# Optimization experiments

Hardware: AMD Instinct MI355X
Metric: run time of the kernel (lower is better)

Reference implementation:

```python
"""One layer of a bidirectional hybrid encoder trunk with parallel head groups.

Layer (pre-RMSNorm, plain residual adds):
  x = x + 1/2 * SwiGLU_1(RMSNorm(x))                      # macaron half-step FFN
  h = RMSNorm(x); z = h @ W_in                             # one combined input projection
  z -> [q | k | v | g] (retention head group) and [p] (pooling channel groups)
  retention: rotary q/k, bidirectional multi-scale decay, chunkwise recurrent form,
             per-head RMS norm, swish(g) output gate
  pooling  : 4 channel groups, centred mean over 2/4/8/16 positions minus self,
             per-group linear map, per-channel scale
  x = x + concat(retention, pooling) @ W_out               # one output projection
  x = x + 1/2 * SwiGLU_2(RMSNorm(x))                      # macaron half-step FFN
Final RMSNorm.

Inputs: x (BATCH, SEQ, D_MODEL) float32, positions (BATCH, SEQ) int32, per-layer
weights stacked over DEPTH. Output: (BATCH, SEQ, D_MODEL).
"""
import jax, jax.numpy as jnp
from jax import lax

D_MODEL = 4096
BATCH = 1
SEQ = 16384
DEPTH = 1

MIX_DIM = D_MODEL
RET_DIM = MIX_DIM // 2
POOL_DIM = MIX_DIM - RET_DIM
RET_HEADS = 8
RET_HEAD_DIM = RET_DIM // RET_HEADS
POOL_WINDOWS = (2, 4, 8, 16)
POOL_GROUPS = len(POOL_WINDOWS)
POOL_GROUP_DIM = POOL_DIM // POOL_GROUPS
PROJ_DIM = 4 * RET_DIM + POOL_DIM
D_FF = ((8 * D_MODEL // 3 + 255) // 256) * 256
CHUNK = 128
ROPE_BASE = 10000.0
EPS = 1e-6


def _rmsnorm(x, gain):
    xf = x.astype(jnp.float32)
    y = xf * lax.rsqrt(jnp.mean(xf * xf, axis=-1, keepdims=True) + EPS)
    return (y * gain.astype(jnp.float32)).astype(x.dtype)


def _swiglu(h, w_gate, w_up, w_down):
    return (jax.nn.silu(h @ w_gate) * (h @ w_up)) @ w_down


def _rotary(t, positions):
    d = t.shape[-1]
    freqs = 1.0 / (ROPE_BASE ** (jnp.arange(0, d, 2, dtype=jnp.float32) / d))
    ang = positions.astype(jnp.float32)[..., None] * freqs
    cos = jnp.cos(ang)[:, :, None, :]
    sin = jnp.sin(ang)[:, :, None, :]
    tf = t.astype(jnp.float32)
    t1, t2 = tf[..., : d // 2], tf[..., d // 2:]
    return jnp.concatenate([t1 * cos - t2 * sin, t1 * sin + t2 * cos], axis=-1)


def _retention_one_direction(q, k, v, log_gamma, include_diag):
    '''Chunkwise retention sum_{m<=n} gamma^(n-m) (q_n . k_m) v_m.
    q, k, v: (B, H, S, D) float32; log_gamma: (H,) float32 (negative).
    include_diag=False drops the m == n term.'''
    b, h, s, d = q.shape
    n_chunks = s // CHUNK

    def to_chunks(t):
        return t.reshape(b, h, n_chunks, CHUNK, t.shape[-1]).transpose(2, 0, 1, 3, 4)

    idx = jnp.arange(CHUNK, dtype=jnp.float32)
    rel = idx[:, None] - idx[None, :]
    mask = (rel >= 0) if include_diag else (rel > 0)
    lg = log_gamma[:, None, None]
    intra_decay = jnp.where(mask[None], jnp.exp(jnp.where(mask[None], rel[None], 0.0) * lg), 0.0)
    q_decay = jnp.exp((idx + 1.0)[None, :] * log_gamma[:, None])[..., None]
    k_decay = jnp.exp((CHUNK - 1.0 - idx)[None, :] * log_gamma[:, None])[..., None]
    chunk_decay = jnp.exp(CHUNK * log_gamma)[:, None, None]

    def step(state, qkv):
        qc, kc, vc = qkv
        scores = jnp.einsum('bhid,bhjd->bhij', qc, kc) * intra_decay
        inner = jnp.einsum('bhij,bhje->bhie', scores, vc)
        cross = jnp.einsum('bhid,bhde->bhie', qc * q_decay, state)
        state = state * chunk_decay + jnp.einsum('bhjd,bhje->bhde', kc * k_decay, vc)
        return state, inner + cross

    state0 = jnp.zeros((b, h, d, v.shape[-1]), jnp.float32)
    _, out = lax.scan(step, state0, (to_chunks(q), to_chunks(k), to_chunks(v)))
    return out.transpose(1, 2, 0, 3, 4).reshape(b, h, s, v.shape[-1])


def _bidirectional_retention(q, k, v, logit_fwd, logit_bwd):
    lg_f = jax.nn.log_sigmoid(logit_fwd.astype(jnp.float32))
    lg_b = jax.nn.log_sigmoid(logit_bwd.astype(jnp.float32))
    out_f = _retention_one_direction(q, k, v, lg_f, True)
    flip = lambda t: t[:, :, ::-1]
    out_b = flip(_retention_one_direction(flip(q), flip(k), flip(v), lg_b, False))
    return out_f + out_b


def _centred_mean_minus_self(p, window):
    b, s, c = p.shape
    cs = jnp.concatenate([jnp.zeros((b, 1, c), p.dtype), jnp.cumsum(p, axis=1)], axis=1)
    lo = window // 2
    hi = window - 1 - lo
    n = jnp.arange(s)
    start = jnp.clip(n - lo, 0, s)
    end = jnp.clip(n + hi + 1, 0, s)
    total = cs[:, end] - cs[:, start]
    count = (end - start).astype(p.dtype)
    return total / count[None, :, None] - p


def setup_inputs(seed: int = 0) -> dict:
    key = jax.random.key(seed)
    ks = jax.random.split(key, 24)
    f32 = jnp.float32

    def nrm(k, shape, fan_in):
        return jax.random.normal(k, shape, f32) * (fan_in ** -0.5)

    def gain(k, shape):
        return 1.0 + 0.02 * jax.random.normal(k, shape, f32)

    hh = jnp.arange(RET_HEADS, dtype=f32)
    gamma = 1.0 - jnp.exp2(-5.0 - hh)
    base_logit = jnp.log(gamma) - jnp.log1p(-gamma)

    x = jax.random.normal(ks[0], (BATCH, SEQ, D_MODEL), f32)
    positions = jnp.broadcast_to(jnp.arange(SEQ, dtype=jnp.int32)[None, :], (BATCH, SEQ))
    return {
        'x': x,
        'positions': positions,
        'ffn1_norm': gain(ks[1], (DEPTH, D_MODEL)),
        'ffn1_w_gate': nrm(ks[2], (DEPTH, D_MODEL, D_FF), D_MODEL),
        'ffn1_w_up': nrm(ks[3], (DEPTH, D_MODEL, D_FF), D_MODEL),
        'ffn1_w_down': nrm(ks[4], (DEPTH, D_FF, D_MODEL), D_FF),
        'mix_norm': gain(ks[5], (DEPTH, D_MODEL)),
        'w_in': nrm(ks[6], (DEPTH, D_MODEL, PROJ_DIM), D_MODEL),
        'ret_decay_fwd': base_logit[None] + 0.1 * jax.random.normal(ks[7], (DEPTH, RET_HEADS), f32),
        'ret_decay_bwd': base_logit[None] + 0.1 * jax.random.normal(ks[8], (DEPTH, RET_HEADS), f32),
        'ret_head_norm': gain(ks[9], (DEPTH, RET_DIM)),
        'pool_w': nrm(ks[10], (DEPTH, POOL_GROUPS, POOL_GROUP_DIM, POOL_GROUP_DIM), POOL_GROUP_DIM),
        'pool_scale': gain(ks[11], (DEPTH, POOL_DIM)),
        'w_out': nrm(ks[12], (DEPTH, MIX_DIM, D_MODEL), MIX_DIM),
        'ffn2_norm': gain(ks[13], (DEPTH, D_MODEL)),
        'ffn2_w_gate': nrm(ks[14], (DEPTH, D_MODEL, D_FF), D_MODEL),
        'ffn2_w_up': nrm(ks[15], (DEPTH, D_MODEL, D_FF), D_MODEL),
        'ffn2_w_down': nrm(ks[16], (DEPTH, D_FF, D_MODEL), D_FF),
        'final_norm': gain(ks[17], (D_MODEL,)),
    }


def reference(x, positions, ffn1_norm, ffn1_w_gate, ffn1_w_up, ffn1_w_down, mix_norm, w_in,
              ret_decay_fwd, ret_decay_bwd, ret_head_norm, pool_w, pool_scale, w_out,
              ffn2_norm, ffn2_w_gate, ffn2_w_up, ffn2_w_down, final_norm):
    b, s, _ = x.shape
    for layer in range(DEPTH):
        x = x + 0.5 * _swiglu(_rmsnorm(x, ffn1_norm[layer]), ffn1_w_gate[layer],
                              ffn1_w_up[layer], ffn1_w_down[layer])

        h = _rmsnorm(x, mix_norm[layer])
        z = h @ w_in[layer]
        q, k, v, g, p = jnp.split(z, [RET_DIM, 2 * RET_DIM, 3 * RET_DIM, 4 * RET_DIM], axis=-1)

        q = _rotary(q.reshape(b, s, RET_HEADS, RET_HEAD_DIM), positions)
        k = _rotary(k.reshape(b, s, RET_HEADS, RET_HEAD_DIM), positions) * (RET_HEAD_DIM ** -0.5)
        v = v.reshape(b, s, RET_HEADS, RET_HEAD_DIM).astype(jnp.float32)
        ret = _bidirectional_retention(q.transpose(0, 2, 1, 3), k.transpose(0, 2, 1, 3),
                                       v.transpose(0, 2, 1, 3),
                                       ret_decay_fwd[layer], ret_decay_bwd[layer])
        ret = ret.transpose(0, 2, 1, 3)
        ret = ret * lax.rsqrt(jnp.mean(ret * ret, axis=-1, keepdims=True) + EPS)
        ret = ret.reshape(b, s, RET_DIM) * ret_head_norm[layer].astype(jnp.float32)
        ret = (ret * jax.nn.silu(g.astype(jnp.float32))).astype(x.dtype)

        pf = p.astype(jnp.float32).reshape(b, s, POOL_GROUPS, POOL_GROUP_DIM)
        pooled = jnp.stack([_centred_mean_minus_self(pf[:, :, gi], w)
                            for gi, w in enumerate(POOL_WINDOWS)], axis=2)
        pool_out = jnp.einsum('bsgc,gcd->bsgd', pooled, pool_w[layer].astype(jnp.float32))
        pool_out = (pool_out.reshape(b, s, POOL_DIM) * pool_scale[layer].astype(jnp.float32)).astype(x.dtype)

        x = x + jnp.concatenate([ret, pool_out], axis=-1) @ w_out[layer]

        x = x + 0.5 * _swiglu(_rmsnorm(x, ffn2_norm[layer]), ffn2_w_gate[layer],
                              ffn2_w_up[layer], ffn2_w_down[layer])
    return _rmsnorm(x, final_norm)
```

## Files before the change

### kernel.hip

```cpp
#include <hip/hip_runtime.h>
#include <cstdio>
#include <cstdint>

namespace pg8 {
#define PG8_LAS __attribute__((address_space(3)))
typedef unsigned short bf16_t;
typedef short bf16x8 __attribute__((ext_vector_type(8)));
typedef float f32x4 __attribute__((ext_vector_type(4)));
typedef unsigned u32x4 __attribute__((ext_vector_type(4)));
constexpr int BM = 256, BK = 64, HALF = 128, HTB = HALF * BK * 2  , STAGE_BYTES = 8 * HTB, NXCD = 8, WGM = 8;

__host__ __device__ __forceinline__ int lds_byte(int r, int c) { const int st = (r >> 4) * 2 + (c >> 5), rr = r & 15, cc = c & 31, ob = rr * 64 + cc * 2; return st * 1024 + (ob ^ (((ob >> 9) & 1) << 5)); }
__host__ __device__ __forceinline__ void stage_rc(int b, int& R, int& C) { const int st = b / 1024, sb = b % 1024, swz = sb ^ (((sb >> 9) & 1) << 5); R = (st >> 1) * 16 + swz / 64; C = (st & 1) * 32 + (swz % 64) / 2; }
__host__ __device__ __forceinline__ int perm32(int rho) { const int n = rho >> 4, i = rho & 15; return 8 * (i >> 2) + 4 * n + (i & 3); }

struct Unit { int pm, pn, z; };
struct Gemm { const bf16_t* A; const bf16_t* Bt; int lda, ldb, K; };

struct SchedGrid {
    int nM, nN, nwg, G, c; size_t astep, bstep;
    __device__ __forceinline__ void init(int nM_, int nN_, int G_, int c_, int lda, int ldb) { nM = nM_; nN = nN_; nwg = nM * nN; G = G_; c = c_; astep = (size_t)BM * lda * 2; bstep = (size_t)BM * ldb * 2; }
    __device__ __forceinline__ bool next(int i, Unit& u) const {
        const long L = (long)i * G + c; if (L >= nwg) return false;
        int wgid = (int)L; { const int q = nwg / NXCD, r = nwg % NXCD, xcd = wgid % NXCD, off = wgid / NXCD; wgid = (xcd < r ? xcd * (q + 1) : r * (q + 1) + (xcd - r) * q) + off; }
// ... 55 lines not shown
            const bool last = (t == nt - 2);
            const char* a1 = cA + (size_t)(t + 1) * kstep;
            const char* a2 = last ? nA : cA + (size_t)(t + 2) * kstep; const char* b2 = last ? nB : cB + (size_t)(t + 2) * kstep;
            const char* a3 = a2 + kstep; const char* b3 = b2 + kstep;
            PG8_LDB(B0, 0, 0); PG8_LDB(B1, 0, 1); PG8_SCHED; PG8_LDA(At, 0, 0); PG8_STAGE(PG8_SA(1, 1), a1 + hstepA, voffA);
            PG8_WAIT_V(8); PG8_WAIT_L(0); PG8_BAR; PG8_MMA(0, 0, At, B0); PG8_MMA(0, 1, At, B1); PG8_BAR; PG8_SCHED;
            PG8_LDA(At, 0, 1); PG8_STAGE(PG8_SB(0, 0), b2, voffB); PG8_STAGE(PG8_SB(0, 1), b2 + hstepB, voffB); PG8_STAGE(PG8_SA(0, 0), a2, voffA);
            PG8_WAIT_V(8); PG8_WAIT_L(0); PG8_BAR; PG8_MMA(1, 0, At, B0); PG8_MMA(1, 1, At, B1); PG8_BAR; PG8_SCHED;
            PG8_LDB(B0, 1, 0); PG8_LDB(B1, 1, 1); PG8_SCHED; PG8_LDA(At, 1, 0); PG8_STAGE(PG8_SA(0, 1), a2 + hstepA, voffA);
            PG8_WAIT_V(8); PG8_WAIT_L(0); PG8_BAR; PG8_MMA(0, 0, At, B0); PG8_MMA(0, 1, At, B1); PG8_BAR; PG8_SCHED;
            PG8_LDA(At, 1, 1); PG8_STAGE(PG8_SB(1, 0), b3, voffB); PG8_STAGE(PG8_SB(1, 1), b3 + hstepB, voffB); PG8_STAGE(PG8_SA(1, 0), a3, voffA);
            PG8_WAIT_V(8); PG8_WAIT_L(0); PG8_BAR; PG8_MMA(1, 0, At, B0); PG8_MMA(1, 1, At, B1); PG8_BAR; PG8_SCHED;
        }
        if (wr == 0) PG8_BAR;
        { int fr2 = fr, fq2 = fq; asm volatile("" : "+v"(fr2), "+v"(fq2));
          E(acc, cur, wr, wc, fr2, fq2); }
        if (!has_next) break;
#pragma unroll
        for (int a = 0; a < 2; ++a)
#pragma unroll
            for (int b = 0; b < 2; ++b)
#pragma unroll
                for (int m = 0; m < 4; ++m)
#pragma unroll
                    for (int n = 0; n < 2; ++n) acc[a][b][m][n] = (f32x4){0.f, 0.f, 0.f, 0.f};
        cur = nxt; cA = nA; cB = nB; ++ui;
        if (wr == 1) PG8_BAR;
    }
    PG8_WAIT_V(0);
    PG8_BAR;
#undef PG8_SA
#undef PG8_SB
#undef PG8_STAGE
#undef PG8_LDA
#undef PG8_LDB
#undef PG8_MMA
#undef PG8_WAIT_V
#undef PG8_WAIT_L
#undef PG8_BAR
#undef PG8_SCHED
}
}

constexpr int NWAVES = 8;
constexpr int S_ = 16384, DM = 4096, FF = 11008, PROJ = 10240, RD = 2048, NH = 8, HD = 256, CH = 256, NCH = S_ / CH, PD = 2048;
constexpr float EPS = 1e-6f;
constexpr int KCAT = 768;

constexpr size_t MiB = 1u << 20;
constexpr size_t WS_CTL = 0, CTL_ZERO_BYTES = 1 * MiB;
constexpr size_t WS_TAB = 1 * MiB;
constexpr size_t WS_CS = 2 * MiB;
constexpr size_t WS_WPOOL = 18 * MiB;
constexpr size_t WS_WIN = 20 * MiB, WS_WOUT = 100 * MiB, WS_WGU2 = 132 * MiB, WS_WD2 = 304 * MiB;
constexpr size_t WS_XB = 390 * MiB;
constexpr size_t WS_WGU1 = 518 * MiB, WS_WD1 = 690 * MiB, WS_ACT = 776 * MiB;
constexpr size_t WS_QROW = 518 * MiB, WS_KROW = 582 * MiB, WS_KDT = 646 * MiB  , WS_GS = 774 * MiB, WS_PB = 838 * MiB, WS_POOLED = 902 * MiB;
constexpr size_t WS_ACAT = 966 * MiB, WS_BCAT = 1158 * MiB, WS_END = 1350 * MiB;
constexpr size_t WS_MIX = 1350 * MiB, WS_END2 = 1478 * MiB;
static_assert(WS_WIN + (size_t)PROJ * DM * 2 <= WS_WOUT && WS_WOUT + (size_t)DM * DM * 2 <= WS_WGU2 && WS_WGU2 + (size_t)2 * FF * DM * 2 <= WS_WD2 && WS_WD2 + (size_t)DM * FF * 2 <= WS_XB, "weights map");
static_assert(WS_XB + (size_t)S_ * DM * 2 <= WS_WGU1 && WS_WGU1 + (size_t)2 * FF * DM * 2 <= WS_WD1 && WS_WD1 + (size_t)DM * FF * 2 <= WS_ACT && WS_ACT + (size_t)S_ * FF * 2 <= WS_END, "ffn map");
static_assert(WS_ACAT + (size_t)NH * S_ * KCAT * 2 <= WS_BCAT && WS_BCAT + (size_t)NH * NCH * HD * KCAT * 2 <= WS_END && WS_POOLED + (size_t)S_ * PD * 2 <= WS_ACAT, "mixer map");
constexpr int CW_BAR = 4096;
constexpr int CW_RSQ = 16384;

constexpr int RING_OFF = 0, RING_BYTES = 131072;
constexpr int LDS_BYTES = 147456;
constexpr int EPI_SCR_OFF = 135168;
constexpr int MISC_OFF = LDS_BYTES - 256;
constexpr int TR_LD = 65, TR_BYTES = 64 * TR_LD * 4;
static_assert(NWAVES * TR_BYTES <= EPI_SCR_OFF + 4096 && EPI_SCR_OFF + 4096 <= MISC_OFF, "LDS map");

#define GAS __attribute__((address_space(1)))
#define LAS __attribute__((address_space(3)))
typedef unsigned short bf16;
typedef unsigned v4u __attribute__((ext_vector_type(4)));
typedef unsigned v2u __attribute__((ext_vector_type(2)));
typedef float f32x4 __attribute__((ext_vector_type(4)));
typedef GAS unsigned gu32;
#define RLX_AGENT __ATOMIC_RELAXED, __HIP_MEMORY_SCOPE_AGENT
#define LDS_WAIT() asm volatile("s_waitcnt lgkmcnt(0)" ::: "memory")
#define VM_WAIT() asm volatile("s_waitcnt vmcnt(0)" ::: "memory")
__device__ __forceinline__ unsigned f2bf(float f) { unsigned u = __builtin_bit_cast(unsigned, f); return (u + 0x7fffu + ((u >> 16) & 1u)) >> 16; }
__device__ __forceinline__ unsigned pk2(float lo, float hi) { return pg8::cvt_pk_bf16(lo, hi); }
__device__ __forceinline__ float bf2f(unsigned h) { return __builtin_bit_cast(float, h << 16); }
__device__ __forceinline__ float fast_exp2(float x) { return __builtin_amdgcn_exp2f(x); }
__device__ __forceinline__ float silu_f(float x) { return x * __builtin_amdgcn_rcpf(1.0f + fast_exp2(-1.4426950408889634f * x)); }
__device__ __forceinline__ float log2_sigmoid(float x) { return -log1pf(expf(-x)) * 1.4426950408889634f; }

#define XB_TMO      128
#define XB_XCNT(j)  (256  + 64 * (j))
#define XB_XSUB(j)  (1280 + 64 * (j))
#define XB_XGEN(j)  (2304 + 64 * (j))
#define XB_TOP      3328
#define XB_TOPGEN   3392
#define XCD_BAR_WORDS 3456
#define XB_SPIN_CAP (1u << 18)

__device__ __forceinline__ unsigned xb_ld(unsigned* p)              { return __hip_atomic_load(p, __ATOMIC_RELAXED, __HIP_MEMORY_SCOPE_AGENT); }
__device__ __forceinline__ unsigned xb_add(unsigned* p, unsigned v) { return __hip_atomic_fetch_add(p, v, __ATOMIC_RELAXED, __HIP_MEMORY_SCOPE_AGENT); }
__device__ __forceinline__ unsigned xb_xcc_id() { return (unsigned)__builtin_amdgcn_s_getreg((3 << 11) | 20) & 0xFu; }
#define XB_SPIN(cond, bar) do { unsigned _sp = 0; while (cond) { __builtin_amdgcn_s_sleep(1); \
    if ((++_sp & 255u) == 0u) { if (xb_ld(&(bar)[XB_TMO])) break; if (_sp > XB_SPIN_CAP) { atomicAdd(&(bar)[XB_TMO], 1u); break; } } } } while (0)

struct XcdBarrier {
    unsigned* bar; unsigned x;
    volatile LAS unsigned* st;
};
__device__ __forceinline__ XcdBarrier xcd_barrier_post(unsigned* bar, volatile LAS unsigned* st) {
    XcdBarrier b; b.bar = bar; b.x = xb_xcc_id(); b.st = st;
    if (threadIdx.x == 0) (void)xb_add(&bar[XB_XCNT(b.x)], 1u);
    return b;
}
__device__ __forceinline__ void xcd_barrier_complete(unsigned* bar, unsigned x, unsigned& nloc, unsigned& nx) {
    const unsigned G = gridDim.x * gridDim.y * gridDim.z;
    unsigned sum, cnt, mine, sp = 0u;
    for (;;) {
        sum = 0u; cnt = 0u; mine = 0u;
#pragma unroll
        for (unsigned j = 0; j < 16; ++j) { const unsigned c = xb_ld(&bar[XB_XCNT(j)]); sum += c; cnt += (c > 0u) ? 1u : 0u; mine = (j == x) ? c : mine; }
        if (sum == G) break;
        __builtin_amdgcn_s_sleep(1);
        if ((++sp & 255u) == 0u) { if (xb_ld(&bar[XB_TMO])) break; if (sp > XB_SPIN_CAP) { atomicAdd(&bar[XB_TMO], 1u); break; } }
    }
    nloc = mine > 0u ? mine : 1u; nx = cnt > 0u ? cnt : 1u;
}
__device__ __forceinline__ void xcd_barrier(const XcdBarrier& b) {
    asm volatile("s_waitcnt vmcnt(0)" ::: "memory");
    __syncthreads();
    if (threadIdx.x == 0) {
        unsigned* bar = b.bar;
        __builtin_amdgcn_s_waitcnt(0);
        unsigned nloc = b.st[0], nx = b.st[1];
        if (nloc == 0u) { xcd_barrier_complete(bar, b.x, nloc, nx); b.st[0] = nloc; b.st[1] = nx; }
        const unsigned old = xb_add(&bar[XB_XSUB(b.x)], 1u);
        const unsigned gen = old / nloc;
        if (old + 1u == (gen + 1u) * nloc) {
            __builtin_amdgcn_fence(__ATOMIC_RELEASE, "agent");
            asm volatile("s_waitcnt vmcnt(0)" ::: "memory");
            const unsigned og = xb_add(&bar[XB_TOP], 1u);
            const unsigned tg = og / nx;
            if (og + 1u == (tg + 1u) * nx) xb_add(&bar[XB_TOPGEN], 1u);
            else XB_SPIN(xb_ld(&bar[XB_TOPGEN]) == tg, bar);
            __builtin_amdgcn_fence(__ATOMIC_ACQUIRE, "agent");
            xb_add(&bar[XB_XGEN(b.x)], 1u);
            asm volatile("s_waitcnt vmcnt(0)" ::: "memory");
        } else {
            XB_SPIN(xb_ld(&bar[XB_XGEN(b.x)]) == gen, bar);
            __builtin_amdgcn_fence(__ATOMIC_ACQUIRE, "agent");
            asm volatile("s_waitcnt vmcnt(0)" ::: "memory");
        }
    }
    __syncthreads();
}

using pg8::Unit;
typedef pg8::f32x4 accv;

__device__ __forceinline__ v4u pack8(const accv& v0, const accv& v1) { v4u w; w.x = pk2(v0[0], v0[1]); w.y = pk2(v0[2], v0[3]); w.z = pk2(v1[0], v1[1]); w.w = pk2(v1[2], v1[3]); return w; }

struct EpiGateUp {
    static constexpr bool PERM = true;
    const float* rowsq; bf16* act;
    __device__ __forceinline__ void operator()(const accv (&acc)[2][2][4][2], const Unit& u, int wr, int wc, int fr, int fq) const {
        const int row0 = u.pm * 256 + wr * 64 + fr, col0 = u.pn * 128 + wc * 32 + 8 * fq;
#pragma unroll
// ... 158 lines not shown
            for (int n = 0; n < 2; ++n) sc[bj][n] = *(const accv*)(pscale + colp + bj * 128 + 4 * n);
#pragma unroll
        for (int ai = 0; ai < 2; ++ai)
#pragma unroll
            for (int m = 0; m < 4; ++m) { bf16* rp = mix + (size_t)(row0 + ai * 128 + m * 16) * DM + RD + colp;
#pragma unroll
                for (int bj = 0; bj < 2; ++bj) *(v4u*)(rp + bj * 128) = pack8(acc[ai][bj][m][0] * sc[bj][0], acc[ai][bj][m][1] * sc[bj][1]); }
    }
};

struct EpiOut {
    static constexpr bool PERM = true;
    const float* hnorm; const bf16* gs; bf16* mix; LAS float* scr;
    __device__ __forceinline__ void operator()(const accv (&acc)[2][2][4][2], const Unit& u, int wr, int wc, int fr, int fq) const {
        const int h = u.pn, c = u.pm; const int i0 = wr * 64 + fr, e0 = wc * 32 + 8 * fq;
#pragma unroll
        for (int ai = 0; ai < 2; ++ai)
#pragma unroll
            for (int m = 0; m < 4; ++m) { float ss = 0.f;
#pragma unroll
                for (int bj = 0; bj < 2; ++bj)
#pragma unroll
                    for (int n = 0; n < 2; ++n) { const accv x = acc[ai][bj][m][n]; ss += (x[0] * x[0] + x[1] * x[1]) + (x[2] * x[2] + x[3] * x[3]); }
                ss += __shfl_xor(ss, 16); ss += __shfl_xor(ss, 32);
                if (fq == 0) scr[(i0 + ai * 128 + m * 16) * 4 + wc] = ss; }
        asm volatile("s_waitcnt lgkmcnt(0)" ::: "memory"); __builtin_amdgcn_s_barrier(); asm volatile("" ::: "memory");
        accv hn[2][2];
#pragma unroll
        for (int bj = 0; bj < 2; ++bj)
#pragma unroll
            for (int n = 0; n < 2; ++n) hn[bj][n] = *(const accv*)(hnorm + h * 256 + bj * 128 + e0 + 4 * n);
#pragma unroll
        for (int ai = 0; ai < 2; ++ai)
#pragma unroll
            for (int m = 0; m < 4; ++m) { const int i = i0 + ai * 128 + m * 16; const accv p = *(const LAS accv*)(scr + i * 4);
                const float rn = 1.0f / sqrtf(((p[0] + p[1]) + (p[2] + p[3])) * (1.0f / HD) + EPS);
                const size_t o = (size_t)(c * 256 + i) * RD + h * 256 + e0;
#pragma unroll
                for (int bj = 0; bj < 2; ++bj) { const v4u gv = *(const v4u*)(gs + o + bj * 128);
                    accv g0, g1; g0[0] = bf2f(gv.x & 0xffffu); g0[1] = bf2f(gv.x >> 16); g0[2] = bf2f(gv.y & 0xffffu); g0[3] = bf2f(gv.y >> 16);
                    g1[0] = bf2f(gv.z & 0xffffu); g1[1] = bf2f(gv.z >> 16); g1[2] = bf2f(gv.w & 0xffffu); g1[3] = bf2f(gv.w >> 16);
                    *(v4u*)(mix + (size_t)(c * 256 + i) * DM + h * 256 + bj * 128 + e0) = pack8(acc[ai][bj][m][0] * rn * hn[bj][0] * g0, acc[ai][bj][m][1] * rn * hn[bj][1] * g1); } }
        asm volatile("s_waitcnt lgkmcnt(0)" ::: "memory"); __builtin_amdgcn_s_barrier(); asm volatile("" ::: "memory");
    }
};

struct SchedKV {
    int G, c;
    __device__ __forceinline__ bool next(int i, Unit& u) const { const int L = i * G + c; if (L >= NH * NCH * 2) return false; u.z = L & 1; u.pm = (L >> 1) & (NCH - 1); u.pn = L >> 7; return true; }
    __device__ __forceinline__ size_t a_off(const Unit& u) const { return ((size_t)(u.pn * NCH + u.pm) * 256 * KCAT) * 2; }
    __device__ __forceinline__ size_t b_off(const Unit& u) const { return ((size_t)u.z * RD * S_ + (size_t)u.pn * 256 * S_ + (size_t)u.pm * 256) * 2; }
};
struct SchedS {
    int G, c;
    __device__ __forceinline__ bool next(int i, Unit& u) const { const int L = i * G + c; if (L >= NH * NCH) return false; u.z = 0; u.pm = L & (NCH - 1); u.pn = L >> 6; return true; }
    __device__ __forceinline__ size_t a_off(const Unit& u) const { return ((size_t)u.pm * 256 * RD + (size_t)u.pn * 256) * 2; }
    __device__ __forceinline__ size_t b_off(const Unit& u) const { return a_off(u); }
};
struct SchedPool {
    int G, c;
    __device__ __forceinline__ bool next(int i, Unit& u) const { const int L = i * G + c; if (L >= NCH * 8) return false; u.z = 0; u.pn = L & 7; u.pm = L >> 3; return true; }
    __device__ __forceinline__ size_t a_off(const Unit& u) const { return ((size_t)u.pm * 256 * PD + (size_t)(u.pn >> 1) * 512) * 2; }
    __device__ __forceinline__ size_t b_off(const Unit& u) const { return ((size_t)u.pn * 256 * 512) * 2; }
};
struct SchedOut {
    int G, c;
    __device__ __forceinline__ bool next(int i, Unit& u) const { const int L = i * G + c; if (L >= NH * NCH) return false; u.z = 0; u.pm = L & (NCH - 1); u.pn = L >> 6; return true; }
    __device__ __forceinline__ size_t a_off(const Unit& u) const { return (((size_t)u.pn * S_ + (size_t)u.pm * 256) * KCAT) * 2; }
    __device__ __forceinline__ size_t b_off(const Unit& u) const { return ((size_t)(u.pn * NCH + u.pm) * 256 * KCAT) * 2; }
};

struct Frame {
    LAS unsigned char* lds;
    volatile LAS unsigned* MISC;
    int tid, lane, wave, G;
};

__device__ __forceinline__ float wave_sum(float v) {
#pragma unroll
    for (int o = 1; o < 64; o <<= 1) v += __shfl_xor(v, o);
    return v;
}

__device__ __forceinline__ void tr_item(const float* __restrict__ W, int K, int N, const float* __restrict__ gain, bf16* WT, int blk, int dblk, int doff, LAS float* scr, int item, int lane) {
    const int nblk = N / 64, kb = item / nblk, nb = item % nblk, k0 = 64 * kb, n0 = 64 * nb;
    const int lr = lane >> 4, lc = (lane & 15) * 4;
    f32x4 v[16];
#pragma unroll
    for (int i = 0; i < 16; ++i) v[i] = *(const f32x4*)(W + (size_t)(k0 + lr + 4 * i) * N + n0 + lc);
#pragma unroll
    for (int i = 0; i < 16; ++i) { const int kk = lr + 4 * i; const float gsc = gain ? gain[k0 + kk] : 1.0f; LAS float* d = scr + kk * TR_LD + lc;
        d[0] = v[i][0] * gsc; d[1] = v[i][1] * gsc; d[2] = v[i][2] * gsc; d[3] = v[i][3] * gsc; }
    LDS_WAIT(); asm volatile("" ::: "memory");
    const int cc = lane & 7;
    const int drow0 = (n0 / blk) * dblk + doff + (n0 % blk);
#pragma unroll
    for (int j = 0; j < 8; ++j) { const int n = (lane >> 3) + 8 * j; const LAS float* s = scr + (8 * cc) * TR_LD + n;
        v4u o; o.x = pk2(s[0 * TR_LD], s[1 * TR_LD]); o.y = pk2(s[2 * TR_LD], s[3 * TR_LD]); o.z = pk2(s[4 * TR_LD], s[5 * TR_LD]); o.w = pk2(s[6 * TR_LD], s[7 * TR_LD]);
        *(v4u*)(WT + (size_t)(drow0 + n) * K + k0 + 8 * cc) = o; }
    LDS_WAIT(); asm volatile("" ::: "memory");
}
__device__ __forceinline__ void tr_matrix(Frame& F, const float* W, int K, int N, const float* gain, bf16* WT, int blk, int dblk, int doff) {
    LAS float* scr = (LAS float*)(F.lds + F.wave * TR_BYTES);
    const int gw = blockIdx.x * NWAVES + F.wave, NGW = F.G * NWAVES, nitems = (K / 64) * (N / 64);
    for (int it = gw; it < nitems; it += NGW) tr_item(W, K, N, gain, WT, blk, dblk, doff, scr, it, F.lane);
}

struct Args { const float* in[19]; const int* pos; float* out; unsigned char* ws; int ph_lo, ph_hi; };
static_assert(sizeof(Args) == 19 * 8 + 8 + 8 + 8 + 8, "Args has no padding");

enum { IN_X = 0, IN_POS = 1, IN_F1N = 2, IN_F1G = 3, IN_F1U = 4, IN_F1D = 5, IN_MIXN = 6, IN_WIN = 7, IN_DECF = 8, IN_DECB = 9, IN_HNORM = 10, IN_POOLW = 11, IN_PSCALE = 12,
       IN_WOUT = 13, IN_F2N = 14, IN_F2G = 15, IN_F2U = 16, IN_F2D = 17, IN_FINN = 18 };
constexpr int NPHASE = 11;
#ifndef MK_DUP
#define MK_DUP (-1)
#endif
#ifndef MK_PHASE_MASK
#define MK_PHASE_MASK 0x7ff
#endif

typedef const __attribute__((address_space(4))) Args* KArgs;
__device__ __forceinline__ KArgs kargs() { KArgs p = (KArgs)__builtin_amdgcn_kernarg_segment_ptr(); asm volatile("" : "+s"(p)); return p; }
#define GP(T, p) ((T*)(GAS T*)(p))
__device__ __forceinline__ void grid_sync(Frame& F) {
    KArgs ap = kargs(); XcdBarrier b; b.bar = (unsigned*)(GP(unsigned char, ap->ws) + WS_CTL) + CW_BAR; b.x = xb_xcc_id(); b.st = F.MISC + 8; xcd_barrier(b);
}

__global__ void __launch_bounds__(NWAVES * 64, 2) fwd_kernel(Args args) {
    extern __shared__ __attribute__((aligned(16))) unsigned char lds[];
    Frame F;
    F.lds = (LAS unsigned char*)lds;
    F.MISC = (volatile LAS unsigned*)(F.lds + MISC_OFF);
    F.tid = threadIdx.x; F.lane = F.tid & 63; F.wave = __builtin_amdgcn_readfirstlane(F.tid >> 6);
    F.G = gridDim.x;
    if (F.tid < 64) F.MISC[F.tid] = 0u;
    __syncthreads();
    { KArgs ap = kargs(); (void)xcd_barrier_post((unsigned*)(GP(unsigned char, ap->ws) + WS_CTL) + CW_BAR, F.MISC + 8); }
    const int lo = args.ph_lo, hi = args.ph_hi;
#define IN(k) (lo <= (k) && (k) < hi)
#define PHON(k) (((MK_PHASE_MASK) >> (k)) & 1)
#define SEAM(k) do { if (IN(k) && IN((k) + 1)) grid_sync(F); } while (0)
#if MK_DUP == 0
#define RL0 for (int rep = 0; rep < 2; ++rep)
#else
#define RL0 if (const int rep = 0; true)
#endif
#if MK_DUP == 1
#define RL1 for (int rep = 0; rep < 2; ++rep)
#else
#define RL1 if (const int rep = 0; true)
#endif
#if MK_DUP == 2
#define RL2 for (int rep = 0; rep < 2; ++rep)
#else
#define RL2 if (const int rep = 0; true)
#endif
#if MK_DUP == 3
#define RL3 for (int rep = 0; rep < 2; ++rep)
#else
#define RL3 if (const int rep = 0; true)
#endif
#if MK_DUP == 4
#define RL4 for (int rep = 0; rep < 2; ++rep)
#else
#define RL4 if (const int rep = 0; true)
#endif
#if MK_DUP == 5
#define RL5 for (int rep = 0; rep < 2; ++rep)
#else
#define RL5 if (const int rep = 0; true)
#endif
#if MK_DUP == 6
#define RL6 for (int rep = 0; rep < 2; ++rep)
#else
#define RL6 if (const int rep = 0; true)
#endif
#if MK_DUP == 7
#define RL7 for (int rep = 0; rep < 2; ++rep)
#else
#define RL7 if (const int rep = 0; true)
#endif
#if MK_DUP == 8
#define RL8 for (int rep = 0; rep < 2; ++rep)
#else
#define RL8 if (const int rep = 0; true)
#endif
#if MK_DUP == 9
#define RL9 for (int rep = 0; rep < 2; ++rep)
#else
#define RL9 if (const int rep = 0; true)
#endif
#if MK_DUP == 10
#define RL10 for (int rep = 0; rep < 2; ++rep)
#else
#define RL10 if (const int rep = 0; true)
#endif
#define PHASE(k) if (PHON(k) && IN(k)) RL##k
#define PHASE_ENV KArgs ap = kargs(); unsigned char* ws = GP(unsigned char, ap->ws); float* rsq = (float*)(ws + WS_CTL) + CW_RSQ; float* xres = GP(float, ap->out); bf16* xb = (bf16*)(ws + WS_XB); \
    float* const dum_rs = (float*)(ws + WS_TAB + 65536); (void)rsq; (void)xres; (void)xb; (void)dum_rs; if (rep) grid_sync(F)
#define AIN(k) GP(const float, ap->in[k])
    const int gw = blockIdx.x * NWAVES + F.wave, NGW = F.G * NWAVES;
    const int gt = blockIdx.x * (NWAVES * 64) + F.tid, NGT = F.G * NWAVES * 64;

    PHASE(0) { PHASE_ENV;
        tr_matrix(F, AIN(IN_F1G), DM, FF, AIN(IN_F1N), (bf16*)(ws + WS_WGU1), 128, 256, 0);
        tr_matrix(F, AIN(IN_F1U), DM, FF, AIN(IN_F1N), (bf16*)(ws + WS_WGU1), 128, 256, 128);
        tr_matrix(F, AIN(IN_F1D), FF, DM, nullptr, (bf16*)(ws + WS_WD1), DM, 0, 0);
        tr_matrix(F, AIN(IN_WIN), DM, PROJ, AIN(IN_MIXN), (bf16*)(ws + WS_WIN), PROJ, 0, 0);
        tr_matrix(F, AIN(IN_WOUT), DM, DM, nullptr, (bf16*)(ws + WS_WOUT), DM, 0, 0);
        tr_matrix(F, AIN(IN_F2G), DM, FF, AIN(IN_F2N), (bf16*)(ws + WS_WGU2), 128, 256, 0);
        tr_matrix(F, AIN(IN_F2U), DM, FF, AIN(IN_F2N), (bf16*)(ws + WS_WGU2), 128, 256, 128);
        tr_matrix(F, AIN(IN_F2D), FF, DM, nullptr, (bf16*)(ws + WS_WD2), DM, 0, 0);
#pragma unroll 1
        for (int g = 0; g < 4; ++g) tr_matrix(F, AIN(IN_POOLW) + (size_t)g * 512 * 512, 512, 512, nullptr, (bf16*)(ws + WS_WPOOL) + (size_t)g * 512 * 512, 512, 0, 0);
        const float* x = AIN(IN_X);
        for (int m = gw; m < S_; m += NGW) {
            const f32x4* xr = (const f32x4*)(x + (size_t)m * DM) + F.lane; float ss = 0.f;
#pragma unroll
            for (int j = 0; j < 16; j += 2) { const f32x4 a = xr[64 * j], b = xr[64 * (j + 1)];
                ss += (a[0] * a[0] + a[1] * a[1]) + (a[2] * a[2] + a[3] * a[3]) + (b[0] * b[0] + b[1] * b[1]) + (b[2] * b[2] + b[3] * b[3]);
                v2u pa, pbv; pa.x = pk2(a[0], a[1]); pa.y = pk2(a[2], a[3]); pbv.x = pk2(b[0], b[1]); pbv.y = pk2(b[2], b[3]);
                *((v2u*)(xb + (size_t)m * DM) + F.lane + 64 * j) = pa; *((v2u*)(xb + (size_t)m * DM) + F.lane + 64 * (j + 1)) = pbv; }
            ss = wave_sum(ss);
            if (F.lane == 0) rsq[m] = ss;
        }
        if (gt < 16) ((float*)(ws + WS_TAB))[gt] = log2_sigmoid((gt < 8 ? AIN(IN_DECF) : AIN(IN_DECB))[gt & 7]);
        float* cst = (float*)(ws + WS_CS); const int* pos = GP(const int, ap->pos);
        for (int t = gt; t < S_ * 128; t += NGT) { const int s = t >> 7, i = t & 127;
            const float pw = (float)pow(10000.0, (double)((float)i * (1.0f / 128.0f))); const float fr = 1.0f / pw;
            const float ang = (float)pos[s] * fr;
            const double rev = (double)ang * 0.15915494309189533577; const float fr_rev = (float)(rev - rint(rev));
            cst[t] = __builtin_amdgcn_cosf(fr_rev); cst[(size_t)S_ * 128 + t] = __builtin_amdgcn_sinf(fr_rev); }
    }
    SEAM(0);

    PHASE(1) { PHASE_ENV;
        pg8::Gemm g{xb, (const bf16*)(ws + WS_WGU1), DM, DM, DM}; pg8::SchedGrid S; S.init(S_ / 256, 2 * FF / 256, F.G, (int)blockIdx.x, DM, DM);
        EpiGateUp E{rsq, (bf16*)(ws + WS_ACT)};
        pg8::gemm_phase(F.lds + RING_OFF, g, S, E);
    }
    SEAM(1);
    PHASE(2) { PHASE_ENV;
        pg8::Gemm g{(const bf16*)(ws + WS_ACT), (const bf16*)(ws + WS_WD1), FF, FF, FF}; pg8::SchedGrid S; S.init(S_ / 256, DM / 256, F.G, (int)blockIdx.x, FF, FF);
        EpiResid E{rep ? (bf16*)(ws + WS_ACAT) : xb, rep ? dum_rs : rsq + S_, 0.5f};
        pg8::gemm_phase(F.lds + RING_OFF, g, S, E);
    }
    SEAM(2);
    PHASE(3) { PHASE_ENV;
        pg8::Gemm g{xb, (const bf16*)(ws + WS_WIN), DM, DM, DM}; pg8::SchedGrid S; S.init(S_ / 256, PROJ / 256, F.G, (int)blockIdx.x, DM, DM);
        EpiZ E{rsq + S_, (const float*)(ws + WS_CS), (const float*)(ws + WS_TAB), (bf16*)(ws + WS_QROW), (bf16*)(ws + WS_KROW), (bf16*)(ws + WS_KDT), (bf16*)(ws + WS_GS), (bf16*)(ws + WS_PB),
               (bf16*)(ws + WS_ACAT), (bf16*)(ws + WS_BCAT)};
        pg8::gemm_phase(F.lds + RING_OFF, g, S, E);
    }
    SEAM(3);
    PHASE(4) { PHASE_ENV;
        {   const bf16* pbuf = (const bf16*)(ws + WS_PB); bf16* pooled = (bf16*)(ws + WS_POOLED);
            for (int t = gt; t < S_ * (PD / 8); t += NGT) { const int s = t >> 8, cv = t & 255, grp = cv >> 6; const int w = 2 << grp, wl = w >> 1;
                int st = s - wl; st = st < 0 ? 0 : st; int en = s + (w - 1 - wl) + 1; en = en > S_ ? S_ : en;
                float a[8];
#pragma unroll
                for (int j = 0; j < 8; ++j) a[j] = 0.f;
                for (int r = st; r < en; ++r) { const v4u pv = *(const v4u*)(pbuf + (size_t)r * PD + cv * 8);
                    a[0] += bf2f(pv.x & 0xffffu); a[1] += bf2f(pv.x >> 16); a[2] += bf2f(pv.y & 0xffffu); a[3] += bf2f(pv.y >> 16);
                    a[4] += bf2f(pv.z & 0xffffu); a[5] += bf2f(pv.z >> 16); a[6] += bf2f(pv.w & 0xffffu); a[7] += bf2f(pv.w >> 16); }
                const v4u sv = *(const v4u*)(pbuf + (size_t)s * PD + cv * 8); const float inv = 1.0f / (float)(en - st);
                v4u o; o.x = pk2(a[0] * inv - bf2f(sv.x & 0xffffu), a[1] * inv - bf2f(sv.x >> 16)); o.y = pk2(a[2] * inv - bf2f(sv.y & 0xffffu), a[3] * inv - bf2f(sv.y >> 16));
                o.z = pk2(a[4] * inv - bf2f(sv.z & 0xffffu), a[5] * inv - bf2f(sv.z >> 16)); o.w = pk2(a[6] * inv - bf2f(sv.w & 0xffffu), a[7] * inv - bf2f(sv.w >> 16));
                *(v4u*)(pooled + (size_t)s * PD + cv * 8) = o; }
            VM_WAIT(); __syncthreads();
        }
        {   pg8::Gemm g{(const bf16*)(ws + WS_BCAT), (const bf16*)(ws + WS_KDT), KCAT, S_, CH}; SchedKV S{F.G, (int)blockIdx.x};
            EpiKV E{(bf16*)(ws + WS_BCAT)};
            pg8::gemm_phase(F.lds + RING_OFF, g, S, E); }
        {   pg8::Gemm g{(const bf16*)(ws + WS_QROW), (const bf16*)(ws + WS_KROW), RD, RD, HD}; SchedS S{F.G, (int)blockIdx.x};
            EpiS E{(const float*)(ws + WS_TAB), (bf16*)(ws + WS_ACAT)};
            pg8::gemm_phase(F.lds + RING_OFF, g, S, E); }
    }
    SEAM(4);
    PHASE(5) { PHASE_ENV;
        if (!rep) {   bf16* bcat = (bf16*)(ws + WS_BCAT);
            for (int t = gt; t < 2 * NH * HD * (HD / 8); t += NGT) { const int dir = t >> 16, rem = t & 65535, h = rem >> 13, e = (rem >> 5) & 255, dv = rem & 31;
                const float l2 = ((const float*)(ws + WS_TAB))[dir * 8 + h]; const float dC = fast_exp2(l2 * (float)CH);
                bf16* p0 = bcat + ((size_t)(h * NCH) * 256 + e) * KCAT + 256 + 256 * dir + dv * 8; const size_t cstep = (size_t)256 * KCAT;
                float run[8];
#pragma unroll
                for (int j = 0; j < 8; ++j) run[j] = 0.f;
#pragma unroll 1
                for (int cb = 0; cb < NCH; cb += 8) { v4u kv[8];
#pragma unroll
                    for (int q = 0; q < 8; ++q) { const int c = dir ? (NCH - 1 - (cb + q)) : (cb + q); kv[q] = *(const v4u*)(p0 + (size_t)c * cstep); }
#pragma unroll
                    for (int q = 0; q < 8; ++q) { const int c = dir ? (NCH - 1 - (cb + q)) : (cb + q);
                        v4u o; o.x = pk2(run[0], run[1]); o.y = pk2(run[2], run[3]); o.z = pk2(run[4], run[5]); o.w = pk2(run[6], run[7]);
                        *(v4u*)(p0 + (size_t)c * cstep) = o;
                        run[0] = run[0] * dC + bf2f(kv[q].x & 0xffffu); run[1] = run[1] * dC + bf2f(kv[q].x >> 16); run[2] = run[2] * dC + bf2f(kv[q].y & 0xffffu); run[3] = run[3] * dC + bf2f(kv[q].y >> 16);
                        run[4] = run[4] * dC + bf2f(kv[q].z & 0xffffu); run[5] = run[5] * dC + bf2f(kv[q].z >> 16); run[6] = run[6] * dC + bf2f(kv[q].w & 0xffffu); run[7] = run[7] * dC + bf2f(kv[q].w >> 16); } } }
            VM_WAIT(); __syncthreads();
        }
        {   pg8::Gemm g{(const bf16*)(ws + WS_POOLED), (const bf16*)(ws + WS_WPOOL), PD, 512, 512}; SchedPool S{F.G, (int)blockIdx.x};
            EpiPool E{AIN(IN_PSCALE), (bf16*)(ws + WS_MIX)};
            pg8::gemm_phase(F.lds + RING_OFF, g, S, E); }
    }
    SEAM(5);
    PHASE(6) { PHASE_ENV;
        pg8::Gemm g{(const bf16*)(ws + WS_ACAT), (const bf16*)(ws + WS_BCAT), KCAT, KCAT, KCAT}; SchedOut S{F.G, (int)blockIdx.x};
        EpiOut E{AIN(IN_HNORM), (const bf16*)(ws + WS_GS), (bf16*)(ws + WS_MIX), (LAS float*)(F.lds + EPI_SCR_OFF)};
        pg8::gemm_phase(F.lds + RING_OFF, g, S, E);
    }
    SEAM(6);
    PHASE(7) { PHASE_ENV;
        pg8::Gemm g{(const bf16*)(ws + WS_MIX), (const bf16*)(ws + WS_WOUT), DM, DM, DM}; pg8::SchedGrid S; S.init(S_ / 256, DM / 256, F.G, (int)blockIdx.x, DM, DM);
        EpiResid E{rep ? (bf16*)(ws + WS_ACAT) : xb, rep ? dum_rs : rsq + 2 * S_, 1.0f};
        pg8::gemm_phase(F.lds + RING_OFF, g, S, E);
    }
    SEAM(7);
    PHASE(8) { PHASE_ENV;
        pg8::Gemm g{xb, (const bf16*)(ws + WS_WGU2), DM, DM, DM}; pg8::SchedGrid S; S.init(S_ / 256, 2 * FF / 256, F.G, (int)blockIdx.x, DM, DM);
        EpiGateUp E{rsq + 2 * S_, (bf16*)(ws + WS_ACT)};
        pg8::gemm_phase(F.lds + RING_OFF, g, S, E);
    }
    SEAM(8);
    PHASE(9) { PHASE_ENV;
        pg8::Gemm g{(const bf16*)(ws + WS_ACT), (const bf16*)(ws + WS_WD2), FF, FF, FF}; pg8::SchedGrid S; S.init(S_ / 256, DM / 256, F.G, (int)blockIdx.x, FF, FF);
        EpiResid E{rep ? (bf16*)(ws + WS_WGU1) : xb, rep ? dum_rs : rsq + 3 * S_, 0.5f};
        pg8::gemm_phase(F.lds + RING_OFF, g, S, E);
    }
    SEAM(9);
    PHASE(10) { PHASE_ENV;
        const float* fn = AIN(IN_FINN);
        const unsigned tmo = __hip_atomic_load((unsigned*)(ws + WS_CTL) + CW_BAR + XB_TMO, RLX_AGENT);
        for (int m = gw; m < S_; m += NGW) { float rs = 1.0f / sqrtf(rsq[3 * S_ + m] * (1.0f / DM) + EPS);
            if (tmo) rs = __builtin_nanf("");
            const v4u* xr = (const v4u*)(xb + (size_t)m * DM) + F.lane; f32x4* orow = (f32x4*)(xres + (size_t)m * DM);
#pragma unroll
            for (int j = 0; j < 8; ++j) { const v4u w = xr[64 * j]; accv a, b; unpack8(w, a, b);
                const f32x4 g0 = *((const f32x4*)fn + 2 * (F.lane + 64 * j)), g1 = *((const f32x4*)fn + 2 * (F.lane + 64 * j) + 1);
                orow[2 * (F.lane + 64 * j)] = a * rs * g0; orow[2 * (F.lane + 64 * j) + 1] = b * rs * g1; } }
    }
#undef IN
#undef SEAM
}

#ifndef MK_N_LAUNCHES
#define MK_N_LAUNCHES 1
#endif
extern "C" void kernel_launch(void* const* d_in, const int* in_sizes, int n_in, void* d_out, int out_size, void* d_ws, size_t ws_size, hipStream_t stream) {
    static int grid = 0;
    if (grid == 0) {
        if (n_in != 19 || in_sizes[0] != S_ * DM || out_size != S_ * DM || ws_size < WS_END2) { fprintf(stderr, "kernel_launch: unexpected shapes (n_in %d, in0 %d, out %d, ws %zu); nothing launched\n", n_in, n_in > 0 ? in_sizes[0] : -1, out_size, ws_size); grid = -1; return; }
        int dev = 0, cus = 0, per_cu = 0;
        if (hipGetDevice(&dev) != hipSuccess || hipDeviceGetAttribute(&cus, hipDeviceAttributeMultiprocessorCount, dev) != hipSuccess) { fprintf(stderr, "kernel_launch: device query failed\n"); grid = -1; return; }
        if (hipFuncSetAttribute((const void*)fwd_kernel, hipFuncAttributeMaxDynamicSharedMemorySize, LDS_BYTES) != hipSuccess) { fprintf(stderr, "kernel_launch: hipFuncSetAttribute failed\n"); grid = -1; return; }
        if (hipOccupancyMaxActiveBlocksPerMultiprocessor(&per_cu, (const void*)fwd_kernel, NWAVES * 64, LDS_BYTES) != hipSuccess || per_cu < 1) { fprintf(stderr, "kernel_launch: occupancy query reports %d workgroups per CU\n", per_cu); per_cu = 1; }
        (void)hipGetLastError();
        grid = cus;
    }
    if (grid < 0) return;
// ... 14 lines not shown
```

Measured before the change: 9.600 ms.

## Overlap weight transposes with GEMM tail, software-pipeline transpose, sliding-window pooling

Moves the W_in and W_out transposes out of the prologue phase and runs them on workgroups that sit idle in the tail of the gate/up GEMM phase. The transpose loop is software-pipelined so the next tile's global loads are issued before the current tile's LDS readback and store. Pooling now computes blocks of 8 rows with a sliding-window running sum instead of re-summing each window. Bf16 packing uses a compiler vector conversion, and a MK_SUB macro is added to gate pooling sub-steps for experiments. The risks are extra register pressure and that the transposes may not finish inside the idle tail.

Measured after the change: 9.487 ms. Within noise of the previous version (-1.2%).

```diff
diff --git a/kernel.hip b/kernel.hip
--- a/kernel.hip
+++ b/kernel.hip
@@ -161,6 +161,9 @@
 #define LDS_WAIT() asm volatile("s_waitcnt lgkmcnt(0)" ::: "memory")
 #define VM_WAIT() asm volatile("s_waitcnt vmcnt(0)" ::: "memory")
 __device__ __forceinline__ unsigned f2bf(float f) { unsigned u = __builtin_bit_cast(unsigned, f); return (u + 0x7fffu + ((u >> 16) & 1u)) >> 16; }
+typedef __bf16 bf16x2_t __attribute__((ext_vector_type(2)));
+typedef float f32x2_t __attribute__((ext_vector_type(2)));
+__device__ __forceinline__ unsigned pk2t(float lo, float hi) { const f32x2_t v = {lo, hi}; return __builtin_bit_cast(unsigned, __builtin_convertvector(v, bf16x2_t)); }
 __device__ __forceinline__ unsigned pk2(float lo, float hi) { return pg8::cvt_pk_bf16(lo, hi); }
 __device__ __forceinline__ float bf2f(unsigned h) { return __builtin_bit_cast(float, h << 16); }
 __device__ __forceinline__ float fast_exp2(float x) { return __builtin_amdgcn_exp2f(x); }
@@ -485,30 +488,54 @@
     return v;
 }
 
-__device__ __forceinline__ void tr_item(const float* __restrict__ W, int K, int N, const float* __restrict__ gain, bf16* WT, int blk, int dblk, int doff, LAS float* scr, int item, int lane) {
-    const int nblk = N / 64, kb = item / nblk, nb = item % nblk, k0 = 64 * kb, n0 = 64 * nb;
+__device__ __forceinline__ void tr_matrix(Frame& F, const float* __restrict__ W, int K, int N, const float* __restrict__ gain, bf16* WT, int blk, int dblk, int doff, int gwi, int ngw) {
+    LAS float* scr = (LAS float*)(F.lds + F.wave * TR_BYTES);
+    const int nblk = N / 64, nitems = (K / 64) * nblk, lane = F.lane;
     const int lr = lane >> 4, lc = (lane & 15) * 4;
-    f32x4 v[16];
-#pragma unroll
-    for (int i = 0; i < 16; ++i) v[i] = *(const f32x4*)(W + (size_t)(k0 + lr + 4 * i) * N + n0 + lc);
-#pragma unroll
-    for (int i = 0; i < 16; ++i) { const int kk = lr + 4 * i; const float gsc = gain ? gain[k0 + kk] : 1.0f; LAS float* d = scr + kk * TR_LD + lc;
-        d[0] = v[i][0] * gsc; d[1] = v[i][1] * gsc; d[2] = v[i][2] * gsc; d[3] = v[i][3] * gsc; }
-    LDS_WAIT(); asm volatile("" ::: "memory");
-    const int cc = lane & 7;
-    const int drow0 = (n0 / blk) * dblk + doff + (n0 % blk);
-#pragma unroll
-    for (int j = 0; j < 8; ++j) { const int n = (lane >> 3) + 8 * j; const LAS float* s = scr + (8 * cc) * TR_LD + n;
-        v4u o; o.x = pk2(s[0 * TR_LD], s[1 * TR_LD]); o.y = pk2(s[2 * TR_LD], s[3 * TR_LD]); o.z = pk2(s[4 * TR_LD], s[5 * TR_LD]); o.w = pk2(s[6 * TR_LD], s[7 * TR_LD]);
-        *(v4u*)(WT + (size_t)(drow0 + n) * K + k0 + 8 * cc) = o; }
-    LDS_WAIT(); asm volatile("" ::: "memory");
-}
-__device__ __forceinline__ void tr_matrix(Frame& F, const float* W, int K, int N, const float* gain, bf16* WT, int blk, int dblk, int doff) {
-    LAS float* scr = (LAS float*)(F.lds + F.wave * TR_BYTES);
-    const int gw = blockIdx.x * NWAVES + F.wave, NGW = F.G * NWAVES, nitems = (K / 64) * (N / 64);
-    for (int it = gw; it < nitems; it += NGW) tr_item(W, K, N, gain, WT, blk, dblk, doff, scr, it, F.lane);
-}
-
+    int it = gwi; if (it >= nitems) return;
+    f32x4 v[16]; float gs[16];
+    int k0 = 64 * (it / nblk), n0 = 64 * (it % nblk);
+#pragma unroll
+    for (int i = 0; i < 16; ++i) { v[i] = *(const f32x4*)(W + (size_t)(k0 + lr + 4 * i) * N + n0 + lc); gs[i] = gain ? gain[k0 + lr + 4 * i] : 1.0f; }
+    for (;;) {
+#pragma unroll
+        for (int i = 0; i < 16; ++i) { LAS float* d = scr + (lr + 4 * i) * TR_LD + lc; d[0] = v[i][0] * gs[i]; d[1] = v[i][1] * gs[i]; d[2] = v[i][2] * gs[i]; d[3] = v[i][3] * gs[i]; }
+        const int ck0 = k0, cn0 = n0; const int itn = it + ngw; const bool more = itn < nitems;
+        if (more) { k0 = 64 * (itn / nblk); n0 = 64 * (itn % nblk);
+#pragma unroll
+            for (int i = 0; i < 16; ++i) { v[i] = *(const f32x4*)(W + (size_t)(k0 + lr + 4 * i) * N + n0 + lc); gs[i] = gain ? gain[k0 + lr + 4 * i] : 1.0f; } }
+        LDS_WAIT(); asm volatile("" ::: "memory");
+        const int cc = lane & 7;
+        const int drow0 = (cn0 / blk) * dblk + doff + (cn0 % blk);
+#pragma unroll
+        for (int j = 0; j < 8; ++j) { const int n = (lane >> 3) + 8 * j; const LAS float* sp = scr + (8 * cc) * TR_LD + n;
+            float t[8];
+#pragma unroll
+            for (int q = 0; q < 8; ++q) t[q] = sp[q * TR_LD];
+            v4u o; o.x = pk2t(t[0], t[1]); o.y = pk2t(t[2], t[3]); o.z = pk2t(t[4], t[5]); o.w = pk2t(t[6], t[7]);
+            *(v4u*)(WT + (size_t)(drow0 + n) * K + ck0 + 8 * cc) = o; }
+        LDS_WAIT(); asm volatile("" ::: "memory");
+        if (!more) break;
+        it = itn;
+    }
+}
+
+template <int W> __device__ __forceinline__ void pooled_block(const bf16* __restrict__ pbuf, bf16* __restrict__ pooled, int s0, int cv) {
+    constexpr int RB = 8, LO = W / 2, HI = W - 1 - LO, NR = RB + W - 1;
+    v4u raw[NR];
+#pragma unroll
+    for (int q = 0; q < NR; ++q) { const int r = s0 - LO + q; const int rc = r < 0 ? 0 : (r >= S_ ? S_ - 1 : r); raw[q] = *(const v4u*)(pbuf + (size_t)rc * PD + cv * 8); }
+#pragma unroll
+    for (int q = 0; q < NR; ++q) { const int r = s0 - LO + q; if (r < 0 || r >= S_) raw[q] = (v4u){0u, 0u, 0u, 0u}; }
+    accv ra = {0.f, 0.f, 0.f, 0.f}, rb = {0.f, 0.f, 0.f, 0.f};
+#pragma unroll
+    for (int q = 0; q < W; ++q) { accv a, b; unpack8(raw[q], a, b); ra += a; rb += b; }
+#pragma unroll
+    for (int i = 0; i < RB; ++i) { const int s = s0 + i; int st = s - LO; st = st < 0 ? 0 : st; int en = s + HI + 1; en = en > S_ ? S_ : en; const float inv = 1.0f / (float)(en - st);
+        accv sa, sb; unpack8(raw[i + LO], sa, sb);
+        *(v4u*)(pooled + (size_t)s * PD + cv * 8) = pack8(ra * inv - sa, rb * inv - sb);
+        if (i < RB - 1) { accv a, b, c, d; unpack8(raw[i + W], a, b); unpack8(raw[i], c, d); ra += a - c; rb += b - d; } }
+}
 struct Args { const float* in[19]; const int* pos; float* out; unsigned char* ws; int ph_lo, ph_hi; };
 static_assert(sizeof(Args) == 19 * 8 + 8 + 8 + 8 + 8, "Args has no padding");
 
@@ -518,6 +545,10 @@
 #ifndef MK_DUP
 #define MK_DUP (-1)
 #endif
+#ifndef MK_SUB
+#define MK_SUB 0
+#endif
+#define SUBON(k) (!rep || MK_SUB == 0 || MK_SUB == (k))
 #ifndef MK_PHASE_MASK
 #define MK_PHASE_MASK 0x7ff
 #endif
@@ -606,16 +637,14 @@
     const int gt = blockIdx.x * (NWAVES * 64) + F.tid, NGT = F.G * NWAVES * 64;
 
     PHASE(0) { PHASE_ENV;
-        tr_matrix(F, AIN(IN_F1G), DM, FF, AIN(IN_F1N), (bf16*)(ws + WS_WGU1), 128, 256, 0);
-        tr_matrix(F, AIN(IN_F1U), DM, FF, AIN(IN_F1N), (bf16*)(ws + WS_WGU1), 128, 256, 128);
-        tr_matrix(F, AIN(IN_F1D), FF, DM, nullptr, (bf16*)(ws + WS_WD1), DM, 0, 0);
-        tr_matrix(F, AIN(IN_WIN), DM, PROJ, AIN(IN_MIXN), (bf16*)(ws + WS_WIN), PROJ, 0, 0);
-        tr_matrix(F, AIN(IN_WOUT), DM, DM, nullptr, (bf16*)(ws + WS_WOUT), DM, 0, 0);
-        tr_matrix(F, AIN(IN_F2G), DM, FF, AIN(IN_F2N), (bf16*)(ws + WS_WGU2), 128, 256, 0);
-        tr_matrix(F, AIN(IN_F2U), DM, FF, AIN(IN_F2N), (bf16*)(ws + WS_WGU2), 128, 256, 128);
-        tr_matrix(F, AIN(IN_F2D), FF, DM, nullptr, (bf16*)(ws + WS_WD2), DM, 0, 0);
+        tr_matrix(F, AIN(IN_F1G), DM, FF, AIN(IN_F1N), (bf16*)(ws + WS_WGU1), 128, 256, 0, gw, NGW);
+        tr_matrix(F, AIN(IN_F1U), DM, FF, AIN(IN_F1N), (bf16*)(ws + WS_WGU1), 128, 256, 128, gw, NGW);
+        tr_matrix(F, AIN(IN_F1D), FF, DM, nullptr, (bf16*)(ws + WS_WD1), DM, 0, 0, gw, NGW);
+        tr_matrix(F, AIN(IN_F2G), DM, FF, AIN(IN_F2N), (bf16*)(ws + WS_WGU2), 128, 256, 0, gw, NGW);
+        tr_matrix(F, AIN(IN_F2U), DM, FF, AIN(IN_F2N), (bf16*)(ws + WS_WGU2), 128, 256, 128, gw, NGW);
+        tr_matrix(F, AIN(IN_F2D), FF, DM, nullptr, (bf16*)(ws + WS_WD2), DM, 0, 0, gw, NGW);
 #pragma unroll 1
-        for (int g = 0; g < 4; ++g) tr_matrix(F, AIN(IN_POOLW) + (size_t)g * 512 * 512, 512, 512, nullptr, (bf16*)(ws + WS_WPOOL) + (size_t)g * 512 * 512, 512, 0, 0);
+        for (int g = 0; g < 4; ++g) tr_matrix(F, AIN(IN_POOLW) + (size_t)g * 512 * 512, 512, 512, nullptr, (bf16*)(ws + WS_WPOOL) + (size_t)g * 512 * 512, 512, 0, 0, gw, NGW);
         const float* x = AIN(IN_X);
         for (int m = gw; m < S_; m += NGW) {
             const f32x4* xr = (const f32x4*)(x + (size_t)m * DM) + F.lane; float ss = 0.f;
@@ -641,6 +670,12 @@
         pg8::Gemm g{xb, (const bf16*)(ws + WS_WGU1), DM, DM, DM}; pg8::SchedGrid S; S.init(S_ / 256, 2 * FF / 256, F.G, (int)blockIdx.x, DM, DM);
         EpiGateUp E{rsq, (bf16*)(ws + WS_ACT)};
         pg8::gemm_phase(F.lds + RING_OFF, g, S, E);
+        if (!rep) {
+            const int nun = (S_ / 256) * (2 * FF / 256), rem = nun % F.G, first = rem, nidle = F.G - first;
+            if ((int)blockIdx.x >= first) { const int gwi = ((int)blockIdx.x - first) * NWAVES + F.wave, ngw = nidle * NWAVES;
+                tr_matrix(F, AIN(IN_WIN), DM, PROJ, AIN(IN_MIXN), (bf16*)(ws + WS_WIN), PROJ, 0, 0, gwi, ngw);
+                tr_matrix(F, AIN(IN_WOUT), DM, DM, nullptr, (bf16*)(ws + WS_WOUT), DM, 0, 0, gwi, ngw); }
+        }
     }
     SEAM(1);
     PHASE(2) { PHASE_ENV;
@@ -657,25 +692,16 @@
     }
     SEAM(3);
     PHASE(4) { PHASE_ENV;
-        {   const bf16* pbuf = (const bf16*)(ws + WS_PB); bf16* pooled = (bf16*)(ws + WS_POOLED);
-            for (int t = gt; t < S_ * (PD / 8); t += NGT) { const int s = t >> 8, cv = t & 255, grp = cv >> 6; const int w = 2 << grp, wl = w >> 1;
-                int st = s - wl; st = st < 0 ? 0 : st; int en = s + (w - 1 - wl) + 1; en = en > S_ ? S_ : en;
-                float a[8];
-#pragma unroll
-                for (int j = 0; j < 8; ++j) a[j] = 0.f;
-                for (int r = st; r < en; ++r) { const v4u pv = *(const v4u*)(pbuf + (size_t)r * PD + cv * 8);
-                    a[0] += bf2f(pv.x & 0xffffu); a[1] += bf2f(pv.x >> 16); a[2] += bf2f(pv.y & 0xffffu); a[3] += bf2f(pv.y >> 16);
-                    a[4] += bf2f(pv.z & 0xffffu); a[5] += bf2f(pv.z >> 16); a[6] += bf2f(pv.w & 0xffffu); a[7] += bf2f(pv.w >> 16); }
-                const v4u sv = *(const v4u*)(pbuf + (size_t)s * PD + cv * 8); const float inv = 1.0f / (float)(en - st);
-                v4u o; o.x = pk2(a[0] * inv - bf2f(sv.x & 0xffffu), a[1] * inv - bf2f(sv.x >> 16)); o.y = pk2(a[2] * inv - bf2f(sv.y & 0xffffu), a[3] * inv - bf2f(sv.y >> 16));
-                o.z = pk2(a[4] * inv - bf2f(sv.z & 0xffffu), a[5] * inv - bf2f(sv.z >> 16)); o.w = pk2(a[6] * inv - bf2f(sv.w & 0xffffu), a[7] * inv - bf2f(sv.w >> 16));
-                *(v4u*)(pooled + (size_t)s * PD + cv * 8) = o; }
+        if (SUBON(1)) {   const bf16* pbuf = (const bf16*)(ws + WS_PB); bf16* pooled = (bf16*)(ws + WS_POOLED);
+            for (int t = gt; t < (S_ / 8) * (PD / 8); t += NGT) { const int s0 = (t >> 8) * 8, cv = t & 255, grp = cv >> 6;
+                if (grp == 0) pooled_block<2>(pbuf, pooled, s0, cv); else if (grp == 1) pooled_block<4>(pbuf, pooled, s0, cv);
+                else if (grp == 2) pooled_block<8>(pbuf, pooled, s0, cv); else pooled_block<16>(pbuf, pooled, s0, cv); }
             VM_WAIT(); __syncthreads();
         }
-        {   pg8::Gemm g{(const bf16*)(ws + WS_BCAT), (const bf16*)(ws + WS_KDT), KCAT, S_, CH}; SchedKV S{F.G, (int)blockIdx.x};
+        if (SUBON(2)) {   pg8::Gemm g{(const bf16*)(ws + WS_BCAT), (const bf16*)(ws + WS_KDT), KCAT, S_, CH}; SchedKV S{F.G, (int)blockIdx.x};
             EpiKV E{(bf16*)(ws + WS_BCAT)};
             pg8::gemm_phase(F.lds + RING_OFF, g, S, E); }
-        {   pg8::Gemm g{(const bf16*)(ws + WS_QROW), (const bf16*)(ws + WS_KROW), RD, RD, HD}; SchedS S{F.G, (int)blockIdx.x};
+        if (SUBON(3)) {   pg8::Gemm g{(const bf16*)(ws + WS_QROW), (const bf16*)(ws + WS_KROW), RD, RD, HD}; SchedS S{F.G, (int)blockIdx.x};
             EpiS E{(const float*)(ws + WS_TAB), (bf16*)(ws + WS_ACAT)};
             pg8::gemm_phase(F.lds + RING_OFF, g, S, E); }
     }
```
